# Kernel optimization log

Hardware: AMD Instinct MI355X
Metric: run time of the kernel (lower is better)

## Reference

```python
import math
import jax, jax.numpy as jnp
from jax import lax
import numpy as np

D_MODEL = 2048
BATCH = 2
SEQ = 4096
DEPTH = 4
DEC_BATCH = 8
DEC_SEQ = 8
PAST_LEN = 16384

D_MIX = D_MODEL
HEAD_DIM_A = 64
D_A = (3 * D_MIX) // 8
H_A = D_A // HEAD_DIM_A
D_B = D_MIX // 4
G_B = 4
C_B = D_B // G_B
CHUNK_B = 128
D_C = D_MIX - D_A - D_B
DH_C = 128
H_C = D_C // DH_C
CHUNK_C = 128
CONV_W = 4
PATTERNS = ((128, 1), (512, 4), (2048, 16))
WIN_MAX = 2048
BLK_A = 128
N_BUCKETS = 32
MAX_DIST = 2048
EPS = 1e-6

_SIZES = (D_A, D_A, D_A, D_A, D_B, D_B, D_B, 2 * D_C, D_C, D_C, D_C, H_C, H_C)
D_IN = sum(_SIZES)
SPLIT_IDX = tuple(int(s) for s in np.cumsum(_SIZES)[:-1])


def _rmsnorm(x, g):
    xf = x.astype(jnp.float32)
    y = xf * lax.rsqrt(jnp.mean(xf * xf, axis=-1, keepdims=True) + EPS)
    return (y * g.astype(jnp.float32)).astype(x.dtype)


def _t5_bucket(dist):
    max_exact = N_BUCKETS // 2
    df = jnp.maximum(dist, 1).astype(jnp.float32)
    large = max_exact + (jnp.log(df / max_exact) / math.log(MAX_DIST / max_exact)
                         * (N_BUCKETS - max_exact)).astype(jnp.int32)
    return jnp.where(dist < max_exact, dist, jnp.minimum(large, N_BUCKETS - 1))


def _combine(outs, lses):
    w = jax.nn.softmax(jnp.stack(lses), axis=0)
    return jnp.einsum('pbsh,pbshd->bshd', w, jnp.stack(outs))


def _dilated_attn_prompt(q, k, v, rel_bias):
    B, S, H, Dh = q.shape
    outs, lses = [], []
    for win, dil in PATTERNS:
        n_back = win // dil
        blk = BLK_A
        nb = -(-S // (dil * blk))
        sp = nb * blk * dil
        padw = ((0, 0), (0, sp - S), (0, 0), (0, 0))
        qs = jnp.pad(q, padw).reshape(B, nb, blk, dil, H, Dh)
        ks = jnp.pad(k, padw).reshape(B, nb, blk, dil, H, Dh)
        vs = jnp.pad(v, padw).reshape(B, nb, blk, dil, H, Dh)
        prev = ((0, 0), (1, 0), (0, 0), (0, 0), (0, 0), (0, 0))
        kk = jnp.concatenate([jnp.pad(ks, prev)[:, :-1], ks], axis=2)
        vv = jnp.concatenate([jnp.pad(vs, prev)[:, :-1], vs], axis=2)
        qi = jnp.arange(blk)[:, None]
        ki = jnp.arange(2 * blk)[None, :]
        j = qi + blk - ki
        band = (j >= 0) & (j <= n_back)
        first = (jnp.arange(nb) == 0)[:, None, None] & (ki < blk)[None]
        mask = band[None] & ~first
        bias = rel_bias[_t5_bucket(jnp.clip(j, 0, n_back) * dil)].astype(jnp.float32).transpose(2, 0, 1)
        s = jnp.einsum('bnqrhd,bnkrhd->bnrhqk', qs, kk).astype(jnp.float32) + bias
        s = jnp.where(mask[None, :, None, None], s, -jnp.inf)
        lse = jax.nn.logsumexp(s, axis=-1)
        p = jnp.exp(s - lse[..., None])
        o = jnp.einsum('bnrhqk,bnkrhd->bnqrhd', p, vv.astype(jnp.float32))
        outs.append(o.reshape(B, sp, H, Dh)[:, :S])
        lses.append(lse.transpose(0, 1, 4, 2, 3).reshape(B, sp, H)[:, :S])
    return _combine(outs, lses)


def _dilated_attn_sample(q, k_all, v_all, rel_bias, n_past):
    T = q.shape[1]
    outs, lses = [], []
    for win, dil in PATTERNS:
        jj = jnp.arange(win // dil + 1)
        idx = n_past + jnp.arange(T)[:, None] - jj[None, :] * dil
        valid = idx >= 0
        idx = jnp.maximum(idx, 0)
        kg = k_all[:, idx]
        vg = v_all[:, idx]
        bias = rel_bias[_t5_bucket(jj * dil)].astype(jnp.float32).T
        s = jnp.einsum('bthd,btjhd->bthj', q, kg).astype(jnp.float32) + bias[None, None]
        s = jnp.where(valid[None, :, None, :], s, -jnp.inf)
        lse = jax.nn.logsumexp(s, axis=-1)
        p = jnp.exp(s - lse[..., None])
        outs.append(jnp.einsum('bthj,btjhd->bthd', p, vg.astype(jnp.float32)))
        lses.append(lse)
    return _combine(outs, lses)


def _sgu(u, vn, w_s, b_s):
    B, S, _ = u.shape
    L = min(CHUNK_B, S)
    nc = S // L
    w = jnp.tril(w_s[:, :L, :L])
    vg = vn.reshape(B, nc, L, G_B, C_B)
    mix = jnp.einsum('gts,bnsgc->bntgc', w, vg) + b_s[:, :L].T[None, None, :, :, None]
    return u * mix.reshape(B, S, D_B).astype(u.dtype)


def _mlstm(q, k, v, i_pre, f_pre, C0, n0, m0):
    B, S, H, D = q.shape
    L = min(CHUNK_C, S)
    nc = S // L
    f32 = jnp.float32
    q = q.astype(f32)
    k = k.astype(f32) * (D ** -0.5)
    v = v.astype(f32)
    ig = i_pre.astype(f32)
    logf = jax.nn.log_sigmoid(f_pre.astype(f32))

    def chunks(a):
        return a.reshape((B, nc, L) + a.shape[2:]).swapaxes(0, 1)

    causal = jnp.tril(jnp.ones((L, L), dtype=bool))

    def step(carry, inp):
        C, n, m = carry
        qc, kc, vc, ic, fc = inp
        bh = jnp.cumsum(fc, axis=1).transpose(0, 2, 1)
        ih = ic.transpose(0, 2, 1)
        dlog = jnp.where(causal, bh[:, :, :, None] - bh[:, :, None, :] + ih[:, :, None, :], -jnp.inf)
        inter = bh + m[:, :, None]
        mt = jnp.maximum(inter, jnp.max(dlog, axis=-1))
        a = jnp.exp(dlog - mt[..., None]) * jnp.einsum('bthd,bshd->bhts', qc, kc)
        w_inter = jnp.exp(inter - mt)
        num = (jnp.einsum('bhts,bshd->bthd', a, vc)
               + w_inter.transpose(0, 2, 1)[..., None] * jnp.einsum('bhkv,bthk->bthv', C, qc))
        den = jnp.sum(a, axis=-1) + w_inter * jnp.einsum('bhk,bthk->bht', n, qc)
        denom = jnp.maximum(jnp.abs(den), jnp.exp(-mt))
        h = num / denom.transpose(0, 2, 1)[..., None]
        bl = bh[:, :, -1]
        g = bl[:, :, None] - bh + ih
        m_new = jnp.maximum(bl + m, jnp.max(g, axis=-1))
        ws = jnp.exp(g - m_new[..., None])
        wc = jnp.exp(bl + m - m_new)
        C_new = wc[..., None, None] * C + jnp.einsum('bhs,bshk,bshv->bhkv', ws, kc, vc)
        n_new = wc[..., None] * n + jnp.einsum('bhs,bshk->bhk', ws, kc)
        return (C_new, n_new, m_new), h

    init = (C0.astype(f32), n0.astype(f32), m0.astype(f32))
    (Cf, nf, mf), hs = lax.scan(step, init, (chunks(q), chunks(k), chunks(v), chunks(ig), chunks(logf)))
    return hs.swapaxes(0, 1).reshape(B, S, H, D), Cf, nf, mf


def _layer(x, c, norm_g, ada_w, ada_b, w_in, qn_g, kn_g, sgu_g, sgu_w, sgu_b, conv_w, conv_b,
           f_bias, i_bias, hn_g, w_out, rel_bias,
           k_buf=None, v_buf=None, conv_buf=None, C0=None, n0=None, m0=None):
    B, S, _ = x.shape
    dt = x.dtype
    f32 = jnp.float32
    mod = jax.nn.silu(c.astype(f32)) @ ada_w.astype(f32) + ada_b.astype(f32)
    shift, scale, gate = jnp.split(mod, 3, axis=-1)
    h = (_rmsnorm(x, norm_g).astype(f32) * (1.0 + scale[:, None]) + shift[:, None]).astype(dt)
    proj = h @ w_in
    (q_a, k_a, v_a, z_a, u_b, v_b, z_b, qk_c, v_c, o_c, z_c, i_c, f_c) = jnp.split(proj, SPLIT_IDX, axis=-1)

    q = _rmsnorm(q_a.reshape(B, S, H_A, HEAD_DIM_A), qn_g) * (HEAD_DIM_A ** -0.5)
    k = _rmsnorm(k_a.reshape(B, S, H_A, HEAD_DIM_A), kn_g)
    v = v_a.reshape(B, S, H_A, HEAD_DIM_A)
    if k_buf is None:
        attn = _dilated_attn_prompt(q, k, v, rel_bias)
        wkeep = min(WIN_MAX, S)
        new_k, new_v = k[:, S - wkeep:], v[:, S - wkeep:]
    else:
        k_all = jnp.concatenate([k_buf.astype(k.dtype), k], axis=1)
        v_all = jnp.concatenate([v_buf.astype(v.dtype), v], axis=1)
        attn = _dilated_attn_sample(q, k_all, v_all, rel_bias, k_buf.shape[1])
        new_k, new_v = k, v
    y_a = attn.reshape(B, S, D_A).astype(dt) * jax.nn.silu(z_a)

    vn = _rmsnorm(v_b, sgu_g)
    y_b = _sgu(u_b, vn, sgu_w, sgu_b) * jax.nn.silu(z_b)

    if conv_buf is None:
        conv_buf = jnp.zeros((B, CONV_W - 1, 2 * D_C), dt)
    xp = jnp.concatenate([conv_buf.astype(qk_c.dtype), qk_c], axis=1)
    qk = conv_b
    for j in range(CONV_W):
        qk = qk + conv_w[j] * xp[:, j:j + S]
    q_c, k_c = jnp.split(jax.nn.silu(qk), 2, axis=-1)
    new_conv = xp[:, -(CONV_W - 1):]
    if C0 is None:
        C0 = jnp.zeros((B, H_C, DH_C, DH_C), f32)
        n0 = jnp.zeros((B, H_C, DH_C), f32)
        m0 = jnp.zeros((B, H_C), f32)
    hc, Cn, nn_, mn = _mlstm(q_c.reshape(B, S, H_C, DH_C), k_c.reshape(B, S, H_C, DH_C),
                             v_c.reshape(B, S, H_C, DH_C), i_c + i_bias, f_c + f_bias, C0, n0, m0)
    hc = _rmsnorm(hc, hn_g.reshape(H_C, DH_C))
    y_c = (hc.reshape(B, S, D_C) * jax.nn.sigmoid(o_c.astype(f32)) * jax.nn.silu(z_c.astype(f32))).astype(dt)

    y = jnp.concatenate([y_a, y_b, y_c], axis=-1) @ w_out
    x = x + (gate[:, None] * y.astype(f32)).astype(dt)
    return x, new_k, new_v, vn, new_conv, Cn, nn_, mn


def setup_inputs(seed: int = 0) -> dict:
    key = jax.random.key(seed)
    ks = jax.random.split(key, 26)
    f32 = jnp.float32

    def nrm(k, shape, s):
        return jax.random.normal(k, shape, f32) * s

    win_buf = min(WIN_MAX, PAST_LEN)
    ada_b = nrm(ks[13], (DEPTH, 3 * D_MODEL), 0.02).at[:, 2 * D_MODEL:].add(1.0)
    return {
        'x_prompt': nrm(ks[0], (BATCH, SEQ, D_MODEL), 1.0),
        'x_sample': nrm(ks[1], (DEC_BATCH, DEC_SEQ, D_MODEL), 1.0),
        'c_prompt': nrm(ks[2], (BATCH, D_MODEL), 1.0),
        'c_sample': nrm(ks[3], (DEC_BATCH, D_MODEL), 1.0),
        'cache_k_win': nrm(ks[4], (DEPTH, DEC_BATCH, win_buf, H_A, HEAD_DIM_A), 1.0),
        'cache_v_win': nrm(ks[5], (DEPTH, DEC_BATCH, win_buf, H_A, HEAD_DIM_A), 1.0),
        'state_conv': nrm(ks[6], (DEPTH, DEC_BATCH, CONV_W - 1, 2 * D_C), 1.0),
        'state_C': nrm(ks[7], (DEPTH, DEC_BATCH, H_C, DH_C, DH_C), 0.1),
        'state_n': nrm(ks[8], (DEPTH, DEC_BATCH, H_C, DH_C), 0.1),
        'state_m': nrm(ks[9], (DEPTH, DEC_BATCH, H_C), 1.0),
        'rel_bias': nrm(ks[10], (N_BUCKETS, H_A), 0.2),
        'norm_g': 1.0 + nrm(ks[11], (DEPTH, D_MODEL), 0.02),
        'ada_w': nrm(ks[12], (DEPTH, D_MODEL, 3 * D_MODEL), 0.1 * D_MODEL ** -0.5),
        'ada_b': ada_b,
        'w_in': nrm(ks[14], (DEPTH, D_MODEL, D_IN), D_MODEL ** -0.5),
        'qn_g': 1.0 + nrm(ks[15], (DEPTH, HEAD_DIM_A), 0.02),
        'kn_g': 1.0 + nrm(ks[16], (DEPTH, HEAD_DIM_A), 0.02),
        'sgu_g': 1.0 + nrm(ks[17], (DEPTH, D_B), 0.02),
        'sgu_w': nrm(ks[18], (DEPTH, G_B, CHUNK_B, CHUNK_B), CHUNK_B ** -0.5),
        'sgu_b': 1.0 + nrm(ks[19], (DEPTH, G_B, CHUNK_B), 0.02),
        'conv_w': nrm(ks[20], (DEPTH, CONV_W, 2 * D_C), CONV_W ** -0.5),
        'conv_b': nrm(ks[21], (DEPTH, 2 * D_C), 0.02),
        'f_bias': 3.0 + 3.0 * jax.random.uniform(ks[22], (DEPTH, H_C), f32),
        'i_bias': nrm(ks[23], (DEPTH, H_C), 0.1),
        'hn_g': 1.0 + nrm(ks[24], (DEPTH, D_C), 0.02),
        'w_out': nrm(ks[25], (DEPTH, D_MIX, D_MODEL), D_MIX ** -0.5),
# ... rest of the reference not shown
```

## Files before the change

kernel.hip:

```cpp
#include <hip/hip_runtime.h>
#include <cstdio>
#include <cstdint>

#ifndef MK_N_LAUNCHES
#define MK_N_LAUNCHES 1
#endif

constexpr int D = 2048, SEQ = 4096, MP = 8192, MS = 64, MV = 8256, MPAD = 8448;
constexpr int DIN = 8460, NPROJ = 8448, NIN = 8704, DEPTH = 4;
constexpr int C_KA = 768, C_VA = 1536, C_ZA = 2304, C_UB = 3072, C_VB = 3584, C_ZB = 4096, C_QKC = 4608, C_VC = 6144, C_OC = 6912, C_ZC = 7680;
constexpr float EPS = 1e-6f;
constexpr size_t O_YP = 0, O_YS = 16777216, O_PK = O_YS + 131072, O_PV = O_PK + 12582912, O_PCONV = O_PV + 12582912, O_PC = O_PCONV + 36864,
                 O_PN = O_PC + 786432, O_PM = O_PN + 6144, O_SK = O_PM + 48, O_SV = O_SK + 196608, O_SGU = O_SV + 196608, O_SCONV = O_SGU + 131072,
                 O_SC = O_SCONV + 147456, O_SN = O_SC + 3145728, O_SM = O_SN + 24576, O_END = O_SM + 192;
constexpr size_t MiB = 1u << 20;
constexpr size_t WS_CTL = 0, CTL_ZERO_BYTES = 1 * MiB;
constexpr size_t WS_MOD = 1 * MiB;
constexpr size_t WS_BIAS = 2 * MiB;
constexpr size_t WS_GEFF = 4 * MiB;
constexpr size_t WS_SSQ = 5 * MiB;
constexpr size_t WS_GATES = 6 * MiB;
constexpr size_t WS_SCAL = 7 * MiB;
constexpr size_t WS_WIN = 8 * MiB;
constexpr size_t WS_WOUT = 144 * MiB;
// ... 48 lines not shown
    for (int o = 1; o < 64; o <<= 1) v += __shfl_xor(v, o);
    return v;
}
__device__ __forceinline__ float wave_max(float v) {
#pragma unroll
    for (int o = 1; o < 64; o <<= 1) v = fmaxf(v, __shfl_xor(v, o));
    return v;
}
__device__ __forceinline__ float rdlane_f(float v, int l) { return __int_as_float(__builtin_amdgcn_readlane(__float_as_int(v), l)); }

struct Args { const float* in[26]; float* out; unsigned char* ws; int ph_lo, ph_hi; };
struct Frame;
struct Frame {
    unsigned char* lds;
    int tid, lane, wave, vcu, G, bx;
};
__device__ __forceinline__ int fresh_tid(const Frame& F) { int t = F.tid; asm volatile("" : "+v"(t)); return t; }
typedef const __attribute__((address_space(4))) Args* kargs_t;
__device__ __forceinline__ kargs_t KA() { kargs_t p = (kargs_t)__builtin_amdgcn_kernarg_segment_ptr(); asm volatile("" : "+s"(p)); return p; }
#define KIN(i) (KA()->in[i])
#define KOUT (KA()->out)
__device__ __forceinline__ float* wsf(size_t off) { return (float*)(KA()->ws + off); }
__device__ __forceinline__ bf16_t* wsh(size_t off) { return (bf16_t*)(KA()->ws + off); }
constexpr size_t WS_DN = WS_SCAL + 2 * 6 * 32 * 4 * 4;
constexpr size_t WS_NE = WS_DN + 12 * 32 * 128 * 4;
enum { I_XP = 0, I_XS, I_CP, I_CS, I_CK, I_CV, I_SCONV, I_SC, I_SN, I_SM, I_RELB, I_NORMG, I_ADAW, I_ADAB, I_WIN, I_QNG, I_KNG, I_SGUG, I_SGUW, I_SGUB, I_CONVW, I_CONVB, I_FB, I_IB, I_HNG, I_WOUT };

namespace pg8 {
constexpr int BM = 256, BK = 64, HALF = 128, HTB = HALF * BK * 2, STAGE_BYTES = 8 * HTB, NXCD = 8, WGM = 8;
__host__ __device__ __forceinline__ int lds_byte(int r, int c) { const int st = (r >> 4) * 2 + (c >> 5), rr = r & 15, cc = c & 31, ob = rr * 64 + cc * 2; return st * 1024 + (ob ^ (((ob >> 9) & 1) << 5)); }
__host__ __device__ __forceinline__ void stage_rc(int b, int& R, int& C) { const int st = b / 1024, sb = b % 1024, swz = sb ^ (((sb >> 9) & 1) << 5); R = (st >> 1) * 16 + swz / 64; C = (st & 1) * 32 + (swz % 64) / 2; }
__host__ __device__ __forceinline__ int perm32(int rho) { const int n = rho >> 4, i = rho & 15; return 8 * (i >> 2) + 4 * n + (i & 3); }

struct Unit { int pm, pn; };
struct Gemm { const bf16_t* A; const bf16_t* Bt; int M, N, K; };
struct StaticOrder {
    int nM, nN, nwg, G, c;
    __host__ __device__ void init(int M, int N, int G_, int c_) { nM = M / BM; nN = N / BM; nwg = nM * nN; G = G_; c = c_; }
    __host__ __device__ bool next(int i, Unit& u) const {
        const long L = (long)i * G + c; if (L >= nwg) return false;
        int wgid = (int)L; { const int q = nwg / NXCD, r = nwg % NXCD, xcd = wgid % NXCD, off = wgid / NXCD; wgid = (xcd < r ? xcd * (q + 1) : r * (q + 1) + (xcd - r) * q) + off; }
        const int nig = WGM * nN, gid = wgid / nig, fm = gid * WGM, gsz = (nM - fm) < WGM ? (nM - fm) : WGM;
        u.pm = fm + ((wgid % nig) % gsz); u.pn = (wgid % nig) / gsz; return true;
    }
    __device__ __forceinline__ void a_ready(const Unit&) const {}
    __device__ __forceinline__ void done(const Unit&) const {}
};

struct OrderIn : StaticOrder {
    int i0, i1;
    __device__ __forceinline__ bool next(int i, Unit& u) const {
        if (i0 + i >= i1) return false;
        if (!StaticOrder::next(i0 + i, u)) return false;
        u.pn = u.pn == 16 ? 9 : (u.pn == 9 ? 16 : (u.pn == 33 ? 10 : (u.pn == 10 ? 33 : u.pn)));
        return true;
    }
};

template <class Epi, class Sched>
__device__ __forceinline__ void gemm_phase(LAS unsigned char* lds, const Gemm g, const Sched& S, const Epi& E, const int tid) {
    const int wid = __builtin_amdgcn_readfirstlane(tid >> 6), lane = tid & 63, wr = wid >> 2, wc = wid & 3, fr = lane & 15, fq = lane >> 4;
    const int K = g.K, nt = K / BK;
    unsigned voffA[2], voffB[2];
#pragma unroll
    for (int i = 0; i < 2; ++i) { int R, C; stage_rc(tid * 16 + i * 8192, R, C); const int Rb = 64 * (R >> 5) + perm32(R & 31);
        voffA[i] = (unsigned)(R * K + C) * 2u; voffB[i] = (unsigned)(Rb * K + C) * 2u; }
    const size_t kstep = (size_t)(BK * 2);
    const size_t hstep = (size_t)HALF * K * 2;
    const size_t hstepB = (size_t)32 * K * 2;
    const size_t tstep = 2 * hstep;
    const unsigned ldsw = (unsigned)wid * 1024u;
    const int aoff = lds_byte(wr * 64 + fr, fq * 8), boff = lds_byte(wc * 32 + fr, fq * 8);
#define PG8_SA(b, h) (((b) * 2 + (h)) * HTB)
#define PG8_SB(b, h) ((4 + (b) * 2 + (h)) * HTB)
#define PG8_STAGE(bufoff, gbase, voff) do { _Pragma("unroll") for (int _i = 0; _i < 2; ++_i) \
        __builtin_amdgcn_global_load_lds((const unsigned*)((const char*)(gbase) + (voff)[_i]), (LAS unsigned*)(lds + (bufoff) + ldsw + _i * 8192), 16, 0, 0); } while (0)
#define PG8_LDA(dst, b, h) do { _Pragma("unroll") for (int m = 0; m < 4; ++m) _Pragma("unroll") for (int k = 0; k < 2; ++k) dst[m][k] = *(const LAS bf16x8*)(lds + PG8_SA(b, h) + aoff + m * 2048 + k * 1024); } while (0)
#define PG8_LDB(dst, b, h) do { _Pragma("unroll") for (int n = 0; n < 2; ++n) _Pragma("unroll") for (int k = 0; k < 2; ++k) dst[n][k] = *(const LAS bf16x8*)(lds + PG8_SB(b, h) + boff + n * 2048 + k * 1024); } while (0)
#define PG8_MMA(ai, bj, At, Bt) do { __builtin_amdgcn_s_setprio(1); _Pragma("unroll") for (int m = 0; m < 4; ++m) _Pragma("unroll") for (int n = 0; n < 2; ++n) _Pragma("unroll") for (int k = 0; k < 2; ++k) \
        acc[ai][bj][m][n] = __builtin_amdgcn_mfma_f32_16x16x32_bf16(Bt[n][k], At[m][k], acc[ai][bj][m][n], 0, 0, 0); __builtin_amdgcn_s_setprio(0); } while (0)
#define PG8_WAIT_V(n) asm volatile("s_waitcnt vmcnt(" #n ")" ::: "memory")
#define PG8_WAIT_L(n) asm volatile("s_waitcnt lgkmcnt(" #n ")" ::: "memory")
#define PG8_BAR __builtin_amdgcn_s_barrier()
#define PG8_SCHED __builtin_amdgcn_sched_barrier(0)
    Unit cur, nxt; int ui = 0;
    if (!S.next(0, cur)) return;
    f32x4 acc[2][2][4][2];
#pragma unroll
    for (int a = 0; a < 2; ++a)
#pragma unroll
        for (int b = 0; b < 2; ++b)
#pragma unroll
            for (int m = 0; m < 4; ++m)
#pragma unroll
                for (int n = 0; n < 2; ++n) acc[a][b][m][n] = (f32x4){0.f, 0.f, 0.f, 0.f};
    bf16x8 At[4][2], B0[2][2], B1[2][2];
    const char* cA = (const char*)g.A + (size_t)cur.pm * tstep; const char* cB = (const char*)g.Bt + (size_t)cur.pn * tstep;
    S.a_ready(cur);
    PG8_STAGE(PG8_SB(0, 0), cB, voffB); PG8_STAGE(PG8_SB(0, 1), cB + hstepB, voffB); PG8_STAGE(PG8_SA(0, 0), cA, voffA); PG8_STAGE(PG8_SA(0, 1), cA + hstep, voffA);
    if (wr == 1) PG8_BAR;
    PG8_WAIT_V(2); PG8_BAR;
    PG8_STAGE(PG8_SB(1, 0), cB + kstep, voffB); PG8_STAGE(PG8_SA(1, 0), cA + kstep, voffA); PG8_STAGE(PG8_SB(1, 1), cB + hstepB + kstep, voffB);
    PG8_WAIT_V(6); PG8_BAR;
    for (;;) {
        const bool has_next = S.next(ui + 1, nxt);
        const char* nA = has_next ? (const char*)g.A + (size_t)nxt.pm * tstep : cA; const char* nB = has_next ? (const char*)g.Bt + (size_t)nxt.pn * tstep : cB;
        for (int t = 0; t < nt; t += 2) {
// ... 373 lines not shown
              btab[(size_t)((l * 3 + p) * 12 + h) * 132 + j] = j <= 128 ? (relb[(int)c_bucket[p][j] * 12 + h] - M) * 1.4426950408889634f : 0.f; } } }
    { const float* sw = KIN(I_SGUW); bf16_t* sg16 = wsh(WS_SGW); for (int o = gt; o < DEPTH * 4 * 128 * 128; o += NGT) { const int s_ = o & 127, t_ = (o >> 7) & 127; sg16[o] = (bf16_t)f2bf(s_ <= t_ ? sw[o] : 0.f); } }
}

__device__ __forceinline__ void bias_unit(Frame& F, int layer, int unit) {
    const int tid = fresh_tid(F), lane = tid & 63, wave = __builtin_amdgcn_readfirstlane(tid >> 6), hh = lane >> 5, l31 = lane & 31;
    const int n0 = unit * 64;
    const float* sh = wsf(WS_MOD) + ((size_t)layer * 10 + (l31 < 10 ? l31 : 0)) * 6144 + wave * 256 + 8 * hh;
    float* part = (float*)F.lds;
    f32x16 acc[2];
#pragma unroll
    for (int b = 0; b < 2; ++b)
#pragma unroll
        for (int i = 0; i < 16; ++i) acc[b][i] = 0.f;
    unsigned char* stg = F.lds + wave * 8192;
    const int lr = lane >> 3, lp = lane & 7;
    const bf16_t* bsrc = wsh(WS_WIN) + ((size_t)layer * NIN + n0 + lr) * D + wave * 256 + lp * 8;
    u32x4 sreg[8];
#pragma unroll
    for (int i = 0; i < 8; ++i) sreg[i] = *(const u32x4*)(bsrc + (size_t)(8 * i) * D);
    __syncthreads();
#pragma unroll 1
    for (int kb = 0; kb < 4; ++kb) {
#pragma unroll
        for (int i = 0; i < 8; ++i) { const int r = 8 * i + lr; *(u32x4*)(stg + r * 128 + ((lp ^ ((r >> 1) & 7)) << 4)) = sreg[i]; }
        if (kb < 3) {
#pragma unroll
            for (int i = 0; i < 8; ++i) sreg[i] = *(const u32x4*)(bsrc + (size_t)(8 * i) * D + 64 * (kb + 1));
        }
#pragma unroll
        for (int k4 = 0; k4 < 4; ++k4) { const int ko = (kb * 4 + k4) * 16;
            u32x4 pw = (u32x4){0u, 0u, 0u, 0u};
            if (l31 < 10) { const f32x4 s0 = *(const f32x4*)(sh + ko), s1 = *(const f32x4*)(sh + ko + 4); pw.x = pk2(s0[0], s0[1]); pw.y = pk2(s0[2], s0[3]); pw.z = pk2(s1[0], s1[1]); pw.w = pk2(s1[2], s1[3]); }
            const bf16x8 a = __builtin_bit_cast(bf16x8, pw);
#pragma unroll
            for (int ct = 0; ct < 2; ++ct) { const int rb = 32 * ct + l31;
                const bf16x8 b = *(const bf16x8*)(stg + rb * 128 + (((2 * k4 + hh) ^ ((rb >> 1) & 7)) << 4));
                acc[ct] = __builtin_amdgcn_mfma_f32_32x32x16_bf16(a, b, acc[ct], 0, 0, 0); }
        }
        asm volatile("s_waitcnt lgkmcnt(0)" ::: "memory");
    }
    __syncthreads();
#pragma unroll
    for (int ct = 0; ct < 2; ++ct)
#pragma unroll
        for (int i = 0; i < 16; ++i) part[(wave * 32 + (i & 3) + 8 * (i >> 2) + 4 * hh) * 68 + 32 * ct + l31] = acc[ct][i];
    __syncthreads();
    for (int o = tid; o < 640; o += 512) { const int j = o >> 6, c = o & 63; float v = 0.f;
#pragma unroll
        for (int w = 0; w < 8; ++w) v += part[(w * 32 + j) * 68 + c];
        wsf(WS_BIAS)[((size_t)layer * 10 + j) * NIN + n0 + c] = v; }
}

__device__ __forceinline__ void bias_unit_fast(Frame& F, int layer, int unit) {
    const int tid = fresh_tid(F), lane = tid & 63, wave = __builtin_amdgcn_readfirstlane(tid >> 6), hh = lane >> 5, l31 = lane & 31;
    const int n0 = unit * 64;
    const float* sh = wsf(WS_MOD) + ((size_t)layer * 10 + (l31 < 10 ? l31 : 0)) * 6144 + wave * 256 + 8 * hh;
    float* part = (float*)F.lds;
    unsigned char* stg = F.lds + wave * 16384;
    const int lr = lane >> 3, lp = lane & 7;
    const bf16_t* bsrc = wsh(WS_WIN) + ((size_t)layer * NIN + n0 + lr) * D + wave * 256 + lp * 8;
    u32x4 sa[16], sb[16], pw[16];
#pragma unroll
    for (int kb = 0; kb < 4; ++kb)
#pragma unroll
        for (int i = 0; i < 4; ++i) sa[kb * 4 + i] = *(const u32x4*)(bsrc + (size_t)(8 * i) * D + 64 * kb);
#pragma unroll
    for (int k = 0; k < 16; ++k) { pw[k] = (u32x4){0u, 0u, 0u, 0u};
        if (l31 < 10) { const f32x4 s0 = *(const f32x4*)(sh + 16 * k), s1 = *(const f32x4*)(sh + 16 * k + 4); pw[k].x = pk2(s0[0], s0[1]); pw[k].y = pk2(s0[2], s0[3]); pw[k].z = pk2(s1[0], s1[1]); pw[k].w = pk2(s1[2], s1[3]); } }
#pragma unroll
    for (int kb = 0; kb < 4; ++kb)
#pragma unroll
        for (int i = 0; i < 4; ++i) sb[kb * 4 + i] = *(const u32x4*)(bsrc + (size_t)(32 + 8 * i) * D + 64 * kb);
    f32x16 acc[2];
#pragma unroll
    for (int c = 0; c < 2; ++c)
#pragma unroll
        for (int i = 0; i < 16; ++i) acc[c][i] = 0.f;
    __syncthreads();
#pragma unroll
    for (int ct = 0; ct < 2; ++ct) {
#pragma unroll
        for (int kb = 0; kb < 4; ++kb)
#pragma unroll
            for (int i = 0; i < 4; ++i) { const int r = 8 * i + lr; *(u32x4*)(stg + kb * 4096 + r * 128 + ((lp ^ ((r >> 1) & 7)) << 4)) = ct ? sb[kb * 4 + i] : sa[kb * 4 + i]; }
        asm volatile("s_waitcnt lgkmcnt(0)" ::: "memory");
#pragma unroll
        for (int k = 0; k < 16; ++k) {
            const bf16x8 a = __builtin_bit_cast(bf16x8, pw[k]);
            const bf16x8 b = *(const bf16x8*)(stg + (k >> 2) * 4096 + l31 * 128 + (((2 * (k & 3) + hh) ^ ((l31 >> 1) & 7)) << 4));
            acc[ct] = __builtin_amdgcn_mfma_f32_32x32x16_bf16(a, b, acc[ct], 0, 0, 0);
        }
        asm volatile("s_waitcnt lgkmcnt(0)" ::: "memory");
    }
    __syncthreads();
#pragma unroll
    for (int ct = 0; ct < 2; ++ct)
#pragma unroll
        for (int i = 0; i < 16; ++i) part[(wave * 32 + (i & 3) + 8 * (i >> 2) + 4 * hh) * 68 + 32 * ct + l31] = acc[ct][i];
    __syncthreads();
    for (int o = tid; o < 640; o += 512) { const int j = o >> 6, c = o & 63; float v = 0.f;
#pragma unroll
        for (int w = 0; w < 8; ++w) v += part[(w * 32 + j) * 68 + c];
        wsf(WS_BIAS)[((size_t)layer * 10 + j) * NIN + n0 + c] = v; }
}

__device__ __forceinline__ void phase_p1(Frame& F, bool dynamic) {
    const int gt = F.bx * 512 + F.tid, NGT = F.G * 512;
    { float* geff = wsf(WS_GEFF); const float* mod = wsf(WS_MOD); const float* ng = KIN(I_NORMG);
      for (int o = gt; o < DEPTH * 10 * D; o += NGT) { const int k = o & 2047, lj = o >> 11, l = lj / 10; geff[o] = ng[l * D + k] * (1.f + mod[(size_t)lj * 6144 + 2048 + k]); } }
    const int gw = F.vcu * 8 + F.wave, NGW = F.G * 8;
    const float* xp_ = KIN(I_XP); const float* xs_ = KIN(I_XS); const float* mod0 = wsf(WS_MOD); const float* ng = KIN(I_NORMG); bf16_t* Ab = wsh(WS_A); float* ssq0 = wsf(WS_SSQ);
    const int NB1 = (F.G == 256) ? 5 : 133;
    const int U_BIAS = 133 + (DEPTH - 1) * NB1; constexpr int U_ROWS = MV / 32; const int U_TOT = U_BIAS + U_ROWS;
    unsigned* ctr = (unsigned*)(KA()->ws + WS_CTL) + CW_Q + 64 * 40;
    volatile unsigned* slot = (volatile unsigned*)(F.lds + LDSCTL_OFF + 64);
    unsigned pre = 0u;
    if (dynamic) { if (F.tid == 0) pre = __hip_atomic_fetch_add(ctr, 1u, __ATOMIC_RELAXED, __HIP_MEMORY_SCOPE_AGENT); } else pre = (unsigned)F.bx;
    for (;;) {
        unsigned uq;
        if (dynamic) { __syncthreads(); if (F.tid == 0) slot[0] = pre; __syncthreads(); uq = slot[0]; if (uq >= (unsigned)U_TOT) break;
            if (F.tid == 0) pre = __hip_atomic_fetch_add(ctr, 1u, __ATOMIC_RELAXED, __HIP_MEMORY_SCOPE_AGENT); }
        else { uq = pre; if (uq >= (unsigned)U_TOT) break; pre += (unsigned)F.G; }
        if (uq < (unsigned)U_BIAS) { if (uq < 133u) bias_unit_fast(F, 0, (int)uq); else { const int r_ = (int)uq - 133; bias_unit_fast(F, 1 + r_ / NB1, 133 - NB1 + r_ % NB1); } continue; }
    {
        const int row0 = ((int)uq - U_BIAS) * 32 + F.wave * 4;
        const int jb = row0 < MP ? (row0 >> 12) : 2 + ((row0 - MP) >> 3);
        const float* xr = row0 < MP ? xp_ + (size_t)row0 * D : xs_ + (size_t)(row0 - MP) * D;
        const float* sc = mod0 + (size_t)jb * 6144 + 2048;
        f32x4 x[4][8];
#pragma unroll
        for (int r = 0; r < 4; ++r)
#pragma unroll
            for (int i = 0; i < 8; ++i) x[r][i] = *(const f32x4*)(xr + (size_t)r * D + (i * 64 + F.lane) * 4);
        float ss[4] = {0.f, 0.f, 0.f, 0.f};
#pragma unroll
        for (int i = 0; i < 8; ++i) {
            const int c = (i * 64 + F.lane) * 4;
            const f32x4 s = *(const f32x4*)(sc + c), g = *(const f32x4*)(ng + c);
            const f32x4 ge = g * (s + 1.f);
#pragma unroll
            for (int r = 0; r < 4; ++r) { const f32x4 xv = x[r][i];
                ss[r] += (xv[0] * xv[0] + xv[1] * xv[1]) + (xv[2] * xv[2] + xv[3] * xv[3]);
                const f32x4 a = xv * ge;
                u32x2 w; w.x = pk2(a[0], a[1]); w.y = pk2(a[2], a[3]);
                *(u32x2*)(Ab + (size_t)(row0 + r) * D + c) = w; }
        }
#pragma unroll
        for (int r = 0; r < 4; ++r) { const float t_ = wave_sum(ss[r]); if (F.lane == 0) ssq0[row0 + r] = t_; }
    }
    }
    __syncthreads();
}

__device__ __forceinline__ void sattn_item(Frame& F, int layer, int it) {
    const int tid = fresh_tid(F), lane = tid & 63, wave = __builtin_amdgcn_readfirstlane(tid >> 6);
    const int t = it & 7, bhh = it >> 3, h = bhh % 12, bs = bhh / 12;
    const int mb = MP + bs * 8, m = mb + t, grp = lane >> 4, dl = lane & 15;
    const bf16_t* P = wsh(WS_PROJ);
    float* wsc = (float*)(F.lds + wave * 4096);
    { const float* relb = KIN(I_RELB);
#pragma unroll
      for (int i = 0; i < 7; ++i) { const int e = lane + 64 * i; if (e < 387) { const int p = (e >= 129) + (e >= 258), j = e - 129 * p; wsc[e] = relb[(int)c_bucket[p][j] * 12 + h] * 1.4426950408889634f; } } }
    const float* ck = KIN(I_CK) + ((size_t)(layer * 8 + bs) * 2048) * 768 + h * 64 + dl * 4;
    const float* cvp = KIN(I_CV) + ((size_t)(layer * 8 + bs) * 2048) * 768 + h * 64 + dl * 4;
    const bf16_t* pk = P + (size_t)mb * NPROJ + C_KA + h * 64 + dl * 4;
    const bf16_t* pv = P + (size_t)mb * NPROJ + C_VA + h * 64 + dl * 4;
    float q0, q1, q2, q3;
    { const u32x2 w = *(const u32x2*)(P + (size_t)m * NPROJ + h * 64 + dl * 4); q0 = bf2f(w.x & 0xffffu); q1 = bf2f(w.x >> 16); q2 = bf2f(w.y & 0xffffu); q3 = bf2f(w.y >> 16); }
    float m_run = -INFINITY, l_run = 0.f; f32x4 o = (f32x4){0.f, 0.f, 0.f, 0.f};
#pragma unroll 1
    for (int i0 = 0; i0 < 112; i0 += 16) {
        f32x4 kv[16], vv[16];
#pragma unroll
        for (int ii = 0; ii < 16; ++ii) {
            int e = 4 * (i0 + ii) + grp; e = e > 386 ? 386 : e;
            const int p = (e >= 129) + (e >= 258), j = e - 129 * p, tk = 2048 + t - (j << (2 * p));
            if (tk < 2048) { kv[ii] = *(const f32x4*)(ck + (size_t)tk * 768); vv[ii] = *(const f32x4*)(cvp + (size_t)tk * 768); }
            else { const u32x2 w = *(const u32x2*)(pk + (size_t)(tk - 2048) * NPROJ), x = *(const u32x2*)(pv + (size_t)(tk - 2048) * NPROJ);
                kv[ii] = (f32x4){bf2f(w.x & 0xffffu), bf2f(w.x >> 16), bf2f(w.y & 0xffffu), bf2f(w.y >> 16)}; vv[ii] = (f32x4){bf2f(x.x & 0xffffu), bf2f(x.x >> 16), bf2f(x.y & 0xffffu), bf2f(x.y >> 16)}; }
        }
        float sc[16]; float cm = -INFINITY;
#pragma unroll
        for (int ii = 0; ii < 16; ++ii) {
            float s_ = q0 * kv[ii][0] + q1 * kv[ii][1] + q2 * kv[ii][2] + q3 * kv[ii][3];
            s_ += __shfl_xor(s_, 1); s_ += __shfl_xor(s_, 2); s_ += __shfl_xor(s_, 4); s_ += __shfl_xor(s_, 8);
            const int e = 4 * (i0 + ii) + grp;
            sc[ii] = e < 387 ? s_ + wsc[e] : -INFINITY; cm = fmaxf(cm, sc[ii]);
        }
        const float mn = fmaxf(m_run, cm);
        const float scale = __builtin_amdgcn_exp2f(m_run - mn);
        l_run *= scale; o = o * scale;
#pragma unroll
        for (int ii = 0; ii < 16; ++ii) { const float pe = __builtin_amdgcn_exp2f(sc[ii] - mn); l_run += pe; o += vv[ii] * pe; }
        m_run = mn;
    }
    { float M = fmaxf(m_run, __shfl_xor(m_run, 16)); M = fmaxf(M, __shfl_xor(M, 32));
      const float f = __builtin_amdgcn_exp2f(m_run - M); l_run *= f; o = o * f;
      l_run += __shfl_xor(l_run, 16); l_run += __shfl_xor(l_run, 32);
#pragma unroll
      for (int c = 0; c < 4; ++c) { float x = o[c]; x += __shfl_xor(x, 16); x += __shfl_xor(x, 32); o[c] = x; } }
    if (grp == 0) {
// ... 741 lines not shown
        const f32x4 x0 = *(const f32x4*)(xin + col), x1 = *(const f32x4*)(xin + col + 4), g0 = *(const f32x4*)gp, g1 = *(const f32x4*)(gp + 4);
        const f32x4 y0 = x0 + g0 * (f32x4){v[0], v[1], v[2], v[3]}, y1 = x1 + g1 * (f32x4){v[4], v[5], v[6], v[7]};
        float* op = KOUT + (size_t)m * D + col; *(f32x4*)op = y0; *(f32x4*)(op + 4) = y1;
        if (layer + 1 < DEPTH) {
            const float* ge = wsf(WS_GEFF) + ((size_t)(layer + 1) * 10 + jb) * D + col;
            const f32x4 a0 = y0 * *(const f32x4*)ge, a1 = y1 * *(const f32x4*)(ge + 4);
            u32x4 w; w.x = pk2(a0[0], a0[1]); w.y = pk2(a0[2], a0[3]); w.z = pk2(a1[0], a1[1]); w.w = pk2(a1[2], a1[3]);
            *(u32x4*)(wsh(WS_A) + (size_t)m * D + col) = w;
            float ss = (y0[0] * y0[0] + y0[1] * y0[1]) + (y0[2] * y0[2] + y0[3] * y0[3]) + (y1[0] * y1[0] + y1[1] * y1[1]) + (y1[2] * y1[2] + y1[3] * y1[3]);
            ss += __shfl_xor(ss, 1); ss += __shfl_xor(ss, 2); ss += __shfl_xor(ss, 4);
            if ((tid & 7) == 0) atomicAdd(wsf(WS_SSQ) + (size_t)(layer + 1) * MPAD + m, ss);
        }
    }
}

constexpr int CW_CNT = 16384;
__device__ __forceinline__ void unit_publish(unsigned* cnt) {
    asm volatile("s_waitcnt vmcnt(0)" ::: "memory");
    __syncthreads();
    if (threadIdx.x == 0) {
        __builtin_amdgcn_fence(__ATOMIC_RELEASE, "agent");
        asm volatile("s_waitcnt vmcnt(0)" ::: "memory");
        __hip_atomic_fetch_add(cnt, 1u, __ATOMIC_RELAXED, __HIP_MEMORY_SCOPE_AGENT);
    }
}
__device__ __forceinline__ void unit_wait(unsigned* cnt, unsigned need) {
    if (threadIdx.x == 0) {
        unsigned sp = 0u;
        while (__hip_atomic_load(cnt, __ATOMIC_RELAXED, __HIP_MEMORY_SCOPE_AGENT) < need) { __builtin_amdgcn_s_sleep(2); if (++sp > (1u << 24)) break; }
        __builtin_amdgcn_fence(__ATOMIC_ACQUIRE, "agent");
        asm volatile("s_waitcnt vmcnt(0)" ::: "memory");
    }
    __syncthreads();
}
__device__ __forceinline__ void phase_ma(Frame& F, int layer, int kinds, bool dynamic) {
    constexpr int U_SKO = 32, U_M1 = 384, U_SGU = 256, U_AT = ATT_JOBS, U_SK = 133, U_TOT = U_SKO + U_M1 + U_SGU + U_AT + U_SK;
    unsigned* ctr = (unsigned*)(KA()->ws + WS_CTL) + CW_Q + 64 * layer;
    unsigned* cnt_sko = (unsigned*)(KA()->ws + WS_CTL) + CW_CNT + 64 * layer;
    volatile unsigned* slot = (volatile unsigned*)(F.lds + LDSCTL_OFF + 64);
    unsigned pre = 0u;
    if (dynamic) { if (F.tid == 0) pre = __hip_atomic_fetch_add(ctr, 1u, __ATOMIC_RELAXED, __HIP_MEMORY_SCOPE_AGENT); }
    else pre = (unsigned)F.bx;
    for (;;) {
        unsigned u;
        if (dynamic) {
            __syncthreads();
            if (F.tid == 0) slot[0] = pre;
            __syncthreads();
            u = slot[0];
            if (u >= (unsigned)U_TOT) break;
            if (F.tid == 0) pre = __hip_atomic_fetch_add(ctr, 1u, __ATOMIC_RELAXED, __HIP_MEMORY_SCOPE_AGENT);
        } else { u = pre; if (u >= (unsigned)U_TOT) break; pre += (unsigned)F.G; }
        int r = (int)u;
        if (r < U_SKO) { if (dynamic && layer > 0 && F.G != 256) { skinny_unit<1>(F, layer - 1, r); unit_publish(cnt_sko); } continue; } r -= U_SKO;
        if (r < U_M1) { if (kinds & 2) m1_unit(F, layer, r); continue; } r -= U_M1;
        if (r < U_SK) { if (kinds & 8) { if (dynamic && layer > 0 && F.G != 256) unit_wait(cnt_sko, (unsigned)U_SKO); skinny_unit<0>(F, layer, r); } continue; } r -= U_SK;
        if (r < U_SGU) { const int g = r & 3, ch = (r >> 2) & 31, b = r >> 7; if (kinds & 4) sgu_unit_mfma(F, layer, b * SEQ + ch * 128, g); continue; } r -= U_SGU;
        if (kinds & 1) attn_job(F, layer, r);
    }
    __syncthreads();
}
__device__ __forceinline__ void phase_mixs(Frame& F, int layer) {
    constexpr int U_SA = 96, U_MS = 48, U_SGUS = 32, U_TOT = U_SA + U_MS + U_SGUS;
    for (int u = F.G - 1 - F.bx; u < U_TOT; u += F.G) {
        int r = u;
        if (r < U_SA) { __syncthreads(); sattn_item(F, layer, r * 8 + F.wave); __syncthreads(); continue; } r -= U_SA;
        if (r < U_MS) { ms_unit(F, layer, r); continue; } r -= U_MS;
        { const int g = r & 3, b = r >> 2; sgu_unit(F, layer, MP + b * 8, 8, g, KOUT + O_SGU + (size_t)(layer * 64 + b * 8) * 512); }
    }
}

__device__ __forceinline__ void phase_m3(Frame& F, int layer, bool dynamic, int kinds) {
    constexpr int U_MIXS = 176, U_M3 = 384, U_CB = 256, U_TOT = U_MIXS + U_M3 + U_CB;
    unsigned* ctr = (unsigned*)(KA()->ws + WS_CTL) + CW_Q + 64 * (DEPTH + layer);
    volatile unsigned* slot = (volatile unsigned*)(F.lds + LDSCTL_OFF + 64);
    unsigned pre = 0u;
    if (dynamic) { if (F.tid == 0) pre = __hip_atomic_fetch_add(ctr, 1u, __ATOMIC_RELAXED, __HIP_MEMORY_SCOPE_AGENT); }
    else pre = (unsigned)F.bx;
    for (;;) {
        unsigned u;
        if (dynamic) {
            __syncthreads();
            if (F.tid == 0) slot[0] = pre;
            __syncthreads();
            u = slot[0];
            if (u >= (unsigned)U_TOT) break;
            if (F.tid == 0) pre = __hip_atomic_fetch_add(ctr, 1u, __ATOMIC_RELAXED, __HIP_MEMORY_SCOPE_AGENT);
        } else { u = pre; if (u >= (unsigned)U_TOT) break; pre += (unsigned)F.G; }
        int r = (int)u;
        if (r < U_MIXS) {
            if (!(kinds & 1)) continue;
            if (r < 96) { if (kinds & 8) { __syncthreads(); sattn_item(F, layer, r * 8 + F.wave); } }
            else if (r < 144) { if (kinds & 16) ms_unit(F, layer, r - 96); }
            else if (kinds & 32) { const int q_ = r - 144, g = q_ & 3, b = q_ >> 2; sgu_unit(F, layer, MP + b * 8, 8, g, KOUT + O_SGU + (size_t)(layer * 64 + b * 8) * 512); }
            continue; } r -= U_MIXS;
        if (r < U_M3) { if (kinds & 2) m3_unit(F, layer, r); continue; } r -= U_M3;
        if (!(kinds & 4)) continue;
#pragma unroll
        for (int i = 0; i < 4; ++i) attn_combine_row(F, r * 32 + F.wave * 4 + i);
    }
    __syncthreads();
}

constexpr int N_PHASES = 2 + 5 * DEPTH;
__global__ void __launch_bounds__(512, 2) fwd_kernel(Args args) {
    extern __shared__ __attribute__((aligned(16))) unsigned char lds[];
    LAS unsigned char* ldsl = (LAS unsigned char*)lds;
    for (int u = threadIdx.x; u < (LDS_BYTES - LDSCTL_OFF) / 4; u += 512) ((LAS unsigned*)(ldsl + LDSCTL_OFF))[u] = 0u;
    __syncthreads();
    unsigned* ctl = (unsigned*)(KA()->ws + WS_CTL);
    XcdBarrier bar; bar.bar = ctl + CW_BAR; bar.x = 0; bar.st = nullptr;
    const int lo = args.ph_lo, hi = args.ph_hi;
    if (hi - lo > 1) bar = xcd_barrier_post(ctl + CW_BAR, (volatile LAS unsigned*)(ldsl + LDSCTL_OFF + 32));

#ifndef DUP_MASK
#define DUP_MASK 0
#endif
    for (int ph2 = 2 * lo; ph2 < 2 * hi; ++ph2) {
        const int ph = ph2 >> 1;
        if (ph2 & 1) {
            const int kk_ = ph < 2 ? ph : 2 + (ph - 2) % 5;
            if (!((DUP_MASK >> kk_) & 1)) { if (DUP_MASK & 128) xcd_barrier(bar); continue; }
        }
        Frame F; F.lds = lds;
        { int t_ = threadIdx.x; asm volatile("" : "+v"(t_)); F.tid = t_; F.lane = t_ & 63; F.wave = __builtin_amdgcn_readfirstlane(t_ >> 6); }
        int bx_ = blockIdx.x; asm volatile("" : "+s"(bx_));
        F.G = gridDim.x; F.vcu = (F.G % 8 == 0) ? (bx_ % 8) * (F.G / 8) + bx_ / 8 : bx_; F.bx = bx_;
#ifndef DBG_MASK
#define DBG_MASK 0xff
#endif
        if (ph == 0) { if (DBG_MASK & 1) phase_p0(F); }
        else if (ph == 1) { if (DBG_MASK & 2) phase_p1(F, !(ph2 & 1)); }
        else {
            const int l = (ph - 2) / 5, k = (ph - 2) % 5;
            if (k == 0) { if (DBG_MASK & 4) {
                pg8::Gemm g{wsh(WS_A), wsh(WS_WIN) + (size_t)l * NIN * D, MP, NIN, D}; pg8::OrderIn S; S.init(MP, NIN, F.G, F.bx); S.i0 = 0; S.i1 = (F.G == 256) ? 4 : (1 << 20);
#ifndef PROBE_NOSTORE
#define PROBE_NOSTORE 0
#endif
                pg8::EpiIn E{l, (PROBE_NOSTORE && (ph2 & 1)) ? 1 : 0};
                if ((F.G == 256) && !(ph2 & 1) && l < DEPTH - 1 && (F.bx & 1)) { bias_unit(F, l + 1, F.bx >> 1); __syncthreads(); }
                pg8::gemm_phase<pg8::EpiIn, pg8::OrderIn>(ldsl, g, S, E, F.tid);
                if ((F.G == 256) && !(ph2 & 1) && l > 0 && !(F.bx & 1) && (F.bx >> 1) < 32) skinny_unit<1>(F, l - 1, F.bx >> 1); }
            } else if (k == 1) {
#ifndef DUP_SUB
#define DUP_SUB 31
#endif
                if (DBG_MASK & 8) {
                    if (!(ph2 & 1) && F.G == 256) {
                        pg8::Gemm g{wsh(WS_A), wsh(WS_WIN) + (size_t)l * NIN * D, MP, NIN, D}; pg8::OrderIn S; S.init(MP, NIN, F.G, F.bx); S.i0 = 4; S.i1 = 5;
                        pg8::EpiIn E{l, 0};
                        pg8::gemm_phase<pg8::EpiIn, pg8::OrderIn>(ldsl, g, S, E, F.tid);
                    }
                    phase_ma(F, l, (ph2 & 1) ? DUP_SUB : 31, !(ph2 & 1));
                }
            } else if (k == 2) {
                if (DBG_MASK & 16) phase_m2(F, l);
            } else if (k == 3) {
                if (DBG_MASK & 32) phase_m3(F, l, !(ph2 & 1), (ph2 & 1) ? DUP_SUB : 63);
            } else if (DBG_MASK & 64) {
                pg8::Gemm g{wsh(WS_YMIX), wsh(WS_WOUT) + (size_t)l * D * D, MP, D, D}; pg8::StaticOrder S; S.init(MP, D, F.G, F.bx);
                pg8::EpiOut E{l, (ph2 & 1) ? 0 : ((DUP_MASK >> 6) & 1)};
                pg8::gemm_phase<pg8::EpiOut, pg8::StaticOrder>(ldsl, g, S, E, F.tid);
                if (l == DEPTH - 1 && !E.nostore) { for (int u = F.bx; u < 32; u += F.G) skinny_unit<1>(F, l, u); }
            }
        }
        if (ph2 + 1 < 2 * hi) xcd_barrier(bar);
    }
}

extern "C" void kernel_launch(void* const* d_in, const int* in_sizes, int n_in, void* d_out, int out_size, void* d_ws, size_t ws_size, hipStream_t stream) {
    static int grid = 0;
    if (grid == 0) {
        if (n_in != 26 || (size_t)out_size != O_END || ws_size < WS_END) { fprintf(stderr, "kernel_launch: unexpected shapes: n_in %d out %d ws %zu\n", n_in, out_size, ws_size); grid = -1; return; }
        int dev = 0, cus = 0, per_cu = 0;
        if (hipGetDevice(&dev) != hipSuccess || hipDeviceGetAttribute(&cus, hipDeviceAttributeMultiprocessorCount, dev) != hipSuccess) { grid = -1; return; }
        if (hipFuncSetAttribute((const void*)fwd_kernel, hipFuncAttributeMaxDynamicSharedMemorySize, LDS_BYTES) != hipSuccess) { fprintf(stderr, "kernel_launch: hipFuncSetAttribute failed\n"); grid = -1; return; }
        if (hipOccupancyMaxActiveBlocksPerMultiprocessor(&per_cu, (const void*)fwd_kernel, 512, LDS_BYTES) != hipSuccess || per_cu < 1) { fprintf(stderr, "kernel_launch: occupancy query says %d blocks/CU\n", per_cu); }
        (void)hipGetLastError();
        grid = cus;
    }
    if (grid < 0) return;
    if (hipMemsetAsync((char*)d_ws + WS_CTL, 0, CTL_ZERO_BYTES, stream) != hipSuccess) return;
    Args a{};
    for (int i = 0; i < 26; ++i) a.in[i] = (const float*)d_in[i];
    a.out = (float*)d_out; a.ws = (unsigned char*)d_ws;
#if MK_N_LAUNCHES == 1
    a.ph_lo = 0; a.ph_hi = N_PHASES;
    hipLaunchKernelGGL(fwd_kernel, dim3(grid), dim3(512), LDS_BYTES, stream, a);
#else
    for (int p = 0; p < N_PHASES; ++p) { a.ph_lo = p; a.ph_hi = p + 1; hipLaunchKernelGGL(fwd_kernel, dim3(grid), dim3(512), LDS_BYTES, stream, a); }
#endif
}
```

Baseline: 2.367 ms.

## Split gate columns out of input GEMM into dedicated gate_unit with fused epilogue

The main input-projection GEMM now covers only the NPROJ projection columns. The 12 gate rows of W_in are computed by a new gate_unit, a skinny MFMA pass over the normalized activations that also applies rstd, the bias and the gate nonlinearity and writes the gates buffer directly. The phase-1 norm loop goes back to processing one row at a time, bias_unit replaces bias_unit_fast, and the skinny_unit work for the previous layer moves out of the GEMM tail into the dynamic m-phase. This removes one mostly-wasted tile column of the big GEMM, but adds a separate gate pass and changes how work is balanced across phases.

After: 2.308 ms. -2.5%, faster.

```diff
diff --git a/kernel.hip b/kernel.hip
--- a/kernel.hip
+++ b/kernel.hip
@@ -124,7 +124,7 @@
     __device__ __forceinline__ bool next(int i, Unit& u) const {
         if (i0 + i >= i1) return false;
         if (!StaticOrder::next(i0 + i, u)) return false;
-        u.pn = u.pn == 16 ? 9 : (u.pn == 9 ? 16 : (u.pn == 33 ? 10 : (u.pn == 10 ? 33 : u.pn)));
+        u.pn = u.pn == 16 ? 9 : (u.pn == 9 ? 16 : u.pn);
         return true;
     }
 };
@@ -604,46 +604,42 @@
         wsf(WS_BIAS)[((size_t)layer * 10 + j) * NIN + n0 + c] = v; }
 }
 
-__device__ __forceinline__ void bias_unit_fast(Frame& F, int layer, int unit) {
+__device__ __forceinline__ void gate_unit(Frame& F, int layer, int unit) {
     const int tid = fresh_tid(F), lane = tid & 63, wave = __builtin_amdgcn_readfirstlane(tid >> 6), hh = lane >> 5, l31 = lane & 31;
-    const int n0 = unit * 64;
-    const float* sh = wsf(WS_MOD) + ((size_t)layer * 10 + (l31 < 10 ? l31 : 0)) * 6144 + wave * 256 + 8 * hh;
+    const int row0 = unit * 64;
+    const bf16_t* wg = wsh(WS_WIN) + ((size_t)layer * NIN + 8448 + (l31 < 12 ? l31 : 0)) * D + wave * 256 + 8 * hh;
     float* part = (float*)F.lds;
-    unsigned char* stg = F.lds + wave * 16384;
+    f32x16 acc[2];
+#pragma unroll
+    for (int b = 0; b < 2; ++b)
+#pragma unroll
+        for (int i = 0; i < 16; ++i) acc[b][i] = 0.f;
+    unsigned char* stg = F.lds + wave * 8192;
     const int lr = lane >> 3, lp = lane & 7;
-    const bf16_t* bsrc = wsh(WS_WIN) + ((size_t)layer * NIN + n0 + lr) * D + wave * 256 + lp * 8;
-    u32x4 sa[16], sb[16], pw[16];
-#pragma unroll
-    for (int kb = 0; kb < 4; ++kb)
-#pragma unroll
-        for (int i = 0; i < 4; ++i) sa[kb * 4 + i] = *(const u32x4*)(bsrc + (size_t)(8 * i) * D + 64 * kb);
-#pragma unroll
-    for (int k = 0; k < 16; ++k) { pw[k] = (u32x4){0u, 0u, 0u, 0u};
-        if (l31 < 10) { const f32x4 s0 = *(const f32x4*)(sh + 16 * k), s1 = *(const f32x4*)(sh + 16 * k + 4); pw[k].x = pk2(s0[0], s0[1]); pw[k].y = pk2(s0[2], s0[3]); pw[k].z = pk2(s1[0], s1[1]); pw[k].w = pk2(s1[2], s1[3]); } }
-#pragma unroll
-    for (int kb = 0; kb < 4; ++kb)
-#pragma unroll
-        for (int i = 0; i < 4; ++i) sb[kb * 4 + i] = *(const u32x4*)(bsrc + (size_t)(32 + 8 * i) * D + 64 * kb);
-    f32x16 acc[2];
-#pragma unroll
-    for (int c = 0; c < 2; ++c)
-#pragma unroll
-        for (int i = 0; i < 16; ++i) acc[c][i] = 0.f;
-    __syncthreads();
-#pragma unroll
-    for (int ct = 0; ct < 2; ++ct) {
-#pragma unroll
-        for (int kb = 0; kb < 4; ++kb)
-#pragma unroll
-            for (int i = 0; i < 4; ++i) { const int r = 8 * i + lr; *(u32x4*)(stg + kb * 4096 + r * 128 + ((lp ^ ((r >> 1) & 7)) << 4)) = ct ? sb[kb * 4 + i] : sa[kb * 4 + i]; }
+    const bf16_t* bsrc = wsh(WS_A) + (size_t)(row0 + lr) * D + wave * 256 + lp * 8;
+    u32x4 sreg[8];
+#pragma unroll
+    for (int i = 0; i < 8; ++i) sreg[i] = *(const u32x4*)(bsrc + (size_t)(8 * i) * D);
+    __syncthreads();
+#pragma unroll 1
+    for (int kb = 0; kb < 4; ++kb) {
+#pragma unroll
+        for (int i = 0; i < 8; ++i) { const int r = 8 * i + lr; *(u32x4*)(stg + r * 128 + ((lp ^ ((r >> 1) & 7)) << 4)) = sreg[i]; }
+        if (kb < 3) {
+#pragma unroll
+            for (int i = 0; i < 8; ++i) sreg[i] = *(const u32x4*)(bsrc + (size_t)(8 * i) * D + 64 * (kb + 1));
+        }
+#pragma unroll
+        for (int k4 = 0; k4 < 4; ++k4) { const int ko = (kb * 4 + k4) * 16;
+            u32x4 pw = (u32x4){0u, 0u, 0u, 0u};
+            if (l31 < 12) pw = *(const u32x4*)(wg + ko);
+            const bf16x8 a = __builtin_bit_cast(bf16x8, pw);
+#pragma unroll
+            for (int ct = 0; ct < 2; ++ct) { const int rb = 32 * ct + l31;
+                const bf16x8 b = *(const bf16x8*)(stg + rb * 128 + (((2 * k4 + hh) ^ ((rb >> 1) & 7)) << 4));
+                acc[ct] = __builtin_amdgcn_mfma_f32_32x32x16_bf16(a, b, acc[ct], 0, 0, 0); }
+        }
         asm volatile("s_waitcnt lgkmcnt(0)" ::: "memory");
-#pragma unroll
-        for (int k = 0; k < 16; ++k) {
-            const bf16x8 a = __builtin_bit_cast(bf16x8, pw[k]);
-            const bf16x8 b = *(const bf16x8*)(stg + (k >> 2) * 4096 + l31 * 128 + (((2 * (k & 3) + hh) ^ ((l31 >> 1) & 7)) << 4));
-            acc[ct] = __builtin_amdgcn_mfma_f32_32x32x16_bf16(a, b, acc[ct], 0, 0, 0);
-        }
-        asm volatile("s_waitcnt lgkmcnt(0)" ::: "memory");
     }
     __syncthreads();
 #pragma unroll
@@ -651,10 +647,14 @@
 #pragma unroll
         for (int i = 0; i < 16; ++i) part[(wave * 32 + (i & 3) + 8 * (i >> 2) + 4 * hh) * 68 + 32 * ct + l31] = acc[ct][i];
     __syncthreads();
-    for (int o = tid; o < 640; o += 512) { const int j = o >> 6, c = o & 63; float v = 0.f;
+    const float* ibias = KIN(I_IB) + layer * 6; const float* fbias = KIN(I_FB) + layer * 6; float* gates = wsf(WS_GATES);
+    for (int o = tid; o < 768; o += 512) { const int j = o >> 6, c = o & 63, row = row0 + c; float v = 0.f;
 #pragma unroll
         for (int w = 0; w < 8; ++w) v += part[(w * 32 + j) * 68 + c];
-        wsf(WS_BIAS)[((size_t)layer * 10 + j) * NIN + n0 + c] = v; }
+        const float rstd = rsqrtf(wsf(WS_SSQ)[(size_t)layer * MPAD + row] * (1.f / 2048.f) + EPS);
+        float val = v * rstd + wsf(WS_BIAS)[((size_t)layer * 10 + (row >> 12)) * NIN + 8448 + j];
+        if (j < 6) val += ibias[j]; else val = logsigf(val + fbias[j - 6]);
+        gates[(size_t)row * 16 + j] = val; }
 }
 
 __device__ __forceinline__ void phase_p1(Frame& F, bool dynamic) {
@@ -674,32 +674,23 @@
         if (dynamic) { __syncthreads(); if (F.tid == 0) slot[0] = pre; __syncthreads(); uq = slot[0]; if (uq >= (unsigned)U_TOT) break;
             if (F.tid == 0) pre = __hip_atomic_fetch_add(ctr, 1u, __ATOMIC_RELAXED, __HIP_MEMORY_SCOPE_AGENT); }
         else { uq = pre; if (uq >= (unsigned)U_TOT) break; pre += (unsigned)F.G; }
-        if (uq < (unsigned)U_BIAS) { if (uq < 133u) bias_unit_fast(F, 0, (int)uq); else { const int r_ = (int)uq - 133; bias_unit_fast(F, 1 + r_ / NB1, 133 - NB1 + r_ % NB1); } continue; }
-    {
-        const int row0 = ((int)uq - U_BIAS) * 32 + F.wave * 4;
-        const int jb = row0 < MP ? (row0 >> 12) : 2 + ((row0 - MP) >> 3);
-        const float* xr = row0 < MP ? xp_ + (size_t)row0 * D : xs_ + (size_t)(row0 - MP) * D;
+        if (uq < (unsigned)U_BIAS) { if (uq < 133u) bias_unit(F, 0, (int)uq); else { const int r_ = (int)uq - 133; bias_unit(F, 1 + r_ / NB1, 133 - NB1 + r_ % NB1); } continue; }
+    for (int row = ((int)uq - U_BIAS) * 32 + F.wave * 4, rend = row + 4; row < rend; ++row) {
+        const int jb = row < MP ? (row >> 12) : 2 + ((row - MP) >> 3);
+        const float* xr = row < MP ? xp_ + (size_t)row * D : xs_ + (size_t)(row - MP) * D;
         const float* sc = mod0 + (size_t)jb * 6144 + 2048;
-        f32x4 x[4][8];
-#pragma unroll
-        for (int r = 0; r < 4; ++r)
-#pragma unroll
-            for (int i = 0; i < 8; ++i) x[r][i] = *(const f32x4*)(xr + (size_t)r * D + (i * 64 + F.lane) * 4);
-        float ss[4] = {0.f, 0.f, 0.f, 0.f};
+        float ss = 0.f;
 #pragma unroll
         for (int i = 0; i < 8; ++i) {
             const int c = (i * 64 + F.lane) * 4;
-            const f32x4 s = *(const f32x4*)(sc + c), g = *(const f32x4*)(ng + c);
-            const f32x4 ge = g * (s + 1.f);
-#pragma unroll
-            for (int r = 0; r < 4; ++r) { const f32x4 xv = x[r][i];
-                ss[r] += (xv[0] * xv[0] + xv[1] * xv[1]) + (xv[2] * xv[2] + xv[3] * xv[3]);
-                const f32x4 a = xv * ge;
-                u32x2 w; w.x = pk2(a[0], a[1]); w.y = pk2(a[2], a[3]);
-                *(u32x2*)(Ab + (size_t)(row0 + r) * D + c) = w; }
-        }
-#pragma unroll
-        for (int r = 0; r < 4; ++r) { const float t_ = wave_sum(ss[r]); if (F.lane == 0) ssq0[row0 + r] = t_; }
+            const f32x4 x = *(const f32x4*)(xr + c), s = *(const f32x4*)(sc + c), g = *(const f32x4*)(ng + c);
+            ss += (x[0] * x[0] + x[1] * x[1]) + (x[2] * x[2] + x[3] * x[3]);
+            const f32x4 a = x * g * (s + 1.f);
+            u32x2 w; w.x = pk2(a[0], a[1]); w.y = pk2(a[2], a[3]);
+            *(u32x2*)(Ab + (size_t)row * D + c) = w;
+        }
+        ss = wave_sum(ss);
+        if (F.lane == 0) ssq0[row] = ss;
     }
     }
     __syncthreads();
@@ -1547,9 +1538,9 @@
             if (F.tid == 0) pre = __hip_atomic_fetch_add(ctr, 1u, __ATOMIC_RELAXED, __HIP_MEMORY_SCOPE_AGENT);
         } else { u = pre; if (u >= (unsigned)U_TOT) break; pre += (unsigned)F.G; }
         int r = (int)u;
-        if (r < U_SKO) { if (dynamic && layer > 0 && F.G != 256) { skinny_unit<1>(F, layer - 1, r); unit_publish(cnt_sko); } continue; } r -= U_SKO;
+        if (r < U_SKO) { if (dynamic && layer > 0) { skinny_unit<1>(F, layer - 1, r); unit_publish(cnt_sko); } continue; } r -= U_SKO;
         if (r < U_M1) { if (kinds & 2) m1_unit(F, layer, r); continue; } r -= U_M1;
-        if (r < U_SK) { if (kinds & 8) { if (dynamic && layer > 0 && F.G != 256) unit_wait(cnt_sko, (unsigned)U_SKO); skinny_unit<0>(F, layer, r); } continue; } r -= U_SK;
+        if (r < U_SK) { if (kinds & 8) { if (dynamic && layer > 0) unit_wait(cnt_sko, (unsigned)U_SKO); skinny_unit<0>(F, layer, r); } continue; } r -= U_SK;
         if (r < U_SGU) { const int g = r & 3, ch = (r >> 2) & 31, b = r >> 7; if (kinds & 4) sgu_unit_mfma(F, layer, b * SEQ + ch * 128, g); continue; } r -= U_SGU;
         if (kinds & 1) attn_job(F, layer, r);
     }
@@ -1629,21 +1620,21 @@
         else {
             const int l = (ph - 2) / 5, k = (ph - 2) % 5;
             if (k == 0) { if (DBG_MASK & 4) {
-                pg8::Gemm g{wsh(WS_A), wsh(WS_WIN) + (size_t)l * NIN * D, MP, NIN, D}; pg8::OrderIn S; S.init(MP, NIN, F.G, F.bx); S.i0 = 0; S.i1 = (F.G == 256) ? 4 : (1 << 20);
+                pg8::Gemm g{wsh(WS_A), wsh(WS_WIN) + (size_t)l * NIN * D, MP, NPROJ, D}; pg8::OrderIn S; S.init(MP, NPROJ, F.G, F.bx); S.i0 = 0; S.i1 = (F.G == 256) ? 4 : (1 << 20);
 #ifndef PROBE_NOSTORE
 #define PROBE_NOSTORE 0
 #endif
                 pg8::EpiIn E{l, (PROBE_NOSTORE && (ph2 & 1)) ? 1 : 0};
                 if ((F.G == 256) && !(ph2 & 1) && l < DEPTH - 1 && (F.bx & 1)) { bias_unit(F, l + 1, F.bx >> 1); __syncthreads(); }
                 pg8::gemm_phase<pg8::EpiIn, pg8::OrderIn>(ldsl, g, S, E, F.tid);
-                if ((F.G == 256) && !(ph2 & 1) && l > 0 && !(F.bx & 1) && (F.bx >> 1) < 32) skinny_unit<1>(F, l - 1, F.bx >> 1); }
+                if (!(ph2 & 1)) { if (F.G == 256) { if (!(F.bx & 1)) gate_unit(F, l, F.bx >> 1); } else for (int u = F.bx; u < 128; u += F.G) gate_unit(F, l, u); } }
             } else if (k == 1) {
 #ifndef DUP_SUB
 #define DUP_SUB 31
 #endif
                 if (DBG_MASK & 8) {
                     if (!(ph2 & 1) && F.G == 256) {
-                        pg8::Gemm g{wsh(WS_A), wsh(WS_WIN) + (size_t)l * NIN * D, MP, NIN, D}; pg8::OrderIn S; S.init(MP, NIN, F.G, F.bx); S.i0 = 4; S.i1 = 5;
+                        pg8::Gemm g{wsh(WS_A), wsh(WS_WIN) + (size_t)l * NIN * D, MP, NPROJ, D}; pg8::OrderIn S; S.init(MP, NPROJ, F.G, F.bx); S.i0 = 4; S.i1 = 5;
                         pg8::EpiIn E{l, 0};
                         pg8::gemm_phase<pg8::EpiIn, pg8::OrderIn>(ldsl, g, S, E, F.tid);
                     }
```
